# Performance work log

Hardware: AMD Instinct MI355X
Metric: run time of the kernel (lower is better)

The kernel has to match this reference:

```python
import math
import jax
import jax.numpy as jnp
from jax import lax

D_MODEL = 1024
BATCH = 8
SEQ = 4096
DEPTH = 2

HEAD_DIM = 64
N_MIXERS = 4
HEADS_PER_MIXER = D_MODEL // (N_MIXERS * HEAD_DIM)
MIX_WIDTH = N_MIXERS * HEADS_PER_MIXER * HEAD_DIM
A_HEADS = HEADS_PER_MIXER
DILATED_BRANCHES = ((128, 1), (512, 4), (2048, 16))
B_Q_HEADS = HEADS_PER_MIXER
B_KV_HEADS = HEADS_PER_MIXER // 2
B_GROUP = B_Q_HEADS // B_KV_HEADS
B_RADIUS = 128
C_HEADS = HEADS_PER_MIXER
C_QK_DIM = HEAD_DIM // 2
C_V_DIM = HEAD_DIM
D_HEADS = HEADS_PER_MIXER
D_Q_RANK = 3 * D_MODEL // 8
D_KV_RANK = D_MODEL // 8
D_NOPE_DIM = HEAD_DIM
D_ROPE_DIM = HEAD_DIM // 2
D_V_DIM = HEAD_DIM
ROPE_THETA = 10000.0
N_ALIBI_HEADS = A_HEADS + B_Q_HEADS + C_HEADS
QUERY_BLOCK = 128
D_FF = ((8 * D_MODEL + 767) // 768) * 256
A_IN = 3 * A_HEADS * HEAD_DIM
B_IN = (B_Q_HEADS + 2 * B_KV_HEADS) * HEAD_DIM
C_IN = C_HEADS * (4 * C_QK_DIM + C_V_DIM)
D_IN = D_Q_RANK + D_KV_RANK + D_ROPE_DIM
IN_WIDTH = A_IN + B_IN + C_IN + D_IN
IN_SPLITS = (A_IN, A_IN + B_IN, A_IN + B_IN + C_IN)
RMS_EPS = 1e-6
NEG_INF = -1e30
LAMBDA_STD = 0.1


def _rms_norm(x, g, eps=RMS_EPS):
    xf = x.astype(jnp.float32)
    y = xf * lax.rsqrt(jnp.mean(xf * xf, axis=-1, keepdims=True) + eps)
    return (y * g.astype(jnp.float32)).astype(x.dtype)


def _alibi_slopes():
    j = jnp.arange(1, N_ALIBI_HEADS + 1, dtype=jnp.float32)
    return jnp.exp2(-8.0 * j / N_ALIBI_HEADS)


def _rope_tables(pos):
    half = D_ROPE_DIM // 2
    inv = jnp.power(ROPE_THETA, -jnp.arange(half, dtype=jnp.float32) / half)
    ang = pos[..., None] * inv
    return jnp.cos(ang), jnp.sin(ang)


def _rope(x, cos, sin):
    half = x.shape[-1] // 2
    xf = x.astype(jnp.float32)
    x1, x2 = xf[..., :half], xf[..., half:]
    return jnp.concatenate([x1 * cos - x2 * sin, x1 * sin + x2 * cos], axis=-1).astype(x.dtype)


def _halo_blocks(a, axis, blk, nb):
    T = a.shape[axis]
    pad = [(0, 0)] * a.ndim
    pad[axis] = (blk, nb * blk - T + blk)
    ap = jnp.pad(a, pad)
    ap = ap.reshape(a.shape[:axis] + (nb + 2, blk) + a.shape[axis + 1:])
    prev = lax.slice_in_dim(ap, 0, nb, axis=axis)
    cur = lax.slice_in_dim(ap, 1, nb + 1, axis=axis)
    nxt = lax.slice_in_dim(ap, 2, nb + 2, axis=axis)
    return jnp.concatenate([prev, cur, nxt], axis=axis + 1)


def _banded_attention(q, k, v, pos, slope, radius, sink=None):
    bsz, G, R, T, Dk = q.shape
    W = radius
    nb = -(-T // W)
    qb = jnp.pad(q, ((0, 0), (0, 0), (0, 0), (0, nb * W - T), (0, 0))).reshape(bsz, G, R, nb, W, Dk)
    kb = _halo_blocks(k, 2, W, nb)
    vb = _halo_blocks(v, 2, W, nb)
    qp = jnp.pad(pos, ((0, 0), (0, nb * W - T))).reshape(bsz, nb, W)
    kp = _halo_blocks(pos, 1, W, nb)
    qi = jnp.arange(nb * W).reshape(nb, W)
    ki = (jnp.arange(nb)[:, None] - 1) * W + jnp.arange(3 * W)[None, :]
    valid = ((ki[:, None, :] >= 0) & (ki[:, None, :] < T)
             & (jnp.abs(qi[:, :, None] - ki[:, None, :]) <= radius))
    dist = jnp.abs(qp[:, :, :, None] - kp[:, :, None, :])
    s = jnp.einsum('bgrnqd,bgnkd->bgrnqk', qb, kb, preferred_element_type=jnp.float32)
    s = s - slope.astype(jnp.float32)[None, :, :, None, None, None] * dist[:, None, None]
    s = jnp.where(valid, s, NEG_INF)
    m = jnp.max(s, axis=-1)
    if sink is not None:
        sk = sink.astype(jnp.float32)[None, :, :, None, None]
        m = jnp.maximum(m, sk)
    p = jnp.exp(s - m[..., None])
    den = jnp.sum(p, axis=-1)
    if sink is not None:
        den = den + jnp.exp(sk - m)
    o = jnp.einsum('bgrnqk,bgnkd->bgrnqd', p.astype(v.dtype), vb,
                   preferred_element_type=jnp.float32) / den[..., None]
    lse = m + jnp.log(den)
    o = o.reshape(bsz, G, R, nb * W, -1)[:, :, :, :T]
    lse = lse.reshape(bsz, G, R, nb * W)[..., :T]
    return o, lse


def _dilated_mixture(q, k, v, pos, slopes):
    bsz, H, T, Dh = q.shape
    outs, lses = [], []
    for window, d in DILATED_BRANCHES:
        n = T // d

        def fold(a, d=d, n=n):
            return a.reshape(bsz, H, n, d, -1).transpose(0, 3, 1, 2, 4).reshape(bsz * d, H, n, a.shape[-1])

        pf = pos.reshape(bsz, n, d).transpose(0, 2, 1).reshape(bsz * d, n)
        o, lse = _banded_attention(fold(q)[:, :, None], fold(k), fold(v), pf,
                                   slopes[:, None], window // (2 * d))
        outs.append(o[:, :, 0].reshape(bsz, d, H, n, Dh).transpose(0, 2, 3, 1, 4).reshape(bsz, H, T, Dh))
        lses.append(lse[:, :, 0].reshape(bsz, d, H, n).transpose(0, 2, 3, 1).reshape(bsz, H, T))
    wts = jax.nn.softmax(jnp.stack(lses), axis=0)
    return jnp.einsum('ibht,ibhtd->bhtd', wts, jnp.stack(outs)).astype(q.dtype)


def _query_blocks(a):
    bsz, H, T, D = a.shape
    return a.reshape(bsz, H, T // QUERY_BLOCK, QUERY_BLOCK, D).transpose(2, 0, 1, 3, 4)


def _merge_query_blocks(o):
    nq, bsz, H, Q, D = o.shape
    return o.transpose(1, 2, 0, 3, 4).reshape(bsz, H, nq * Q, D)


def _diff_attention(q1, q2, k1, k2, v, pos, slopes, lam):
    bsz, H, T, _ = q1.shape
    pb = pos.reshape(bsz, T // QUERY_BLOCK, QUERY_BLOCK).transpose(1, 0, 2)

    def block(args):
        q1b, q2b, pq = args
        bias = -slopes[None, :, None, None] * jnp.abs(pq[:, None, :, None] - pos[:, None, None, :])
        a1 = jax.nn.softmax(jnp.einsum('bhqd,bhkd->bhqk', q1b, k1, preferred_element_type=jnp.float32) + bias, axis=-1)
        a2 = jax.nn.softmax(jnp.einsum('bhqd,bhkd->bhqk', q2b, k2, preferred_element_type=jnp.float32) + bias, axis=-1)
        return jnp.einsum('bhqk,bhkd->bhqd', (a1 - lam * a2).astype(v.dtype), v,
                          preferred_element_type=jnp.float32)

    return _merge_query_blocks(lax.map(block, (_query_blocks(q1), _query_blocks(q2), pb)))


def _mla_attention(q_nope, q_rope, k_nope, k_rope, v):
    def block(args):
        qn, qr = args
        s = (jnp.einsum('bhqd,bhkd->bhqk', qn, k_nope, preferred_element_type=jnp.float32)
             + jnp.einsum('bhqd,bkd->bhqk', qr, k_rope, preferred_element_type=jnp.float32))
        p = jax.nn.softmax(s, axis=-1)
        return jnp.einsum('bhqk,bhkd->bhqd', p.astype(v.dtype), v, preferred_element_type=jnp.float32)

    return _merge_query_blocks(lax.map(block, (_query_blocks(q_nope), _query_blocks(q_rope))))


def _hybrid_token_mixer(h, pos, cos, sin, layer, w_in, sink, lq1, lk1, lq2, lk2,
                        g_diff, g_q, g_kv, w_uq, w_ukv, w_out):
    bsz, T, _ = h.shape
    slopes = _alibi_slopes()
    sl_b = slopes[:B_Q_HEADS]
    sl_c = slopes[B_Q_HEADS:B_Q_HEADS + C_HEADS]
    sl_a = slopes[B_Q_HEADS + C_HEADS:]
    z = jnp.einsum('btd,de->bte', h, w_in)
    z_a, z_b, z_c, z_d = jnp.split(z, IN_SPLITS, axis=-1)

    qa, ka, va = [t.reshape(bsz, T, A_HEADS, HEAD_DIM).transpose(0, 2, 1, 3)
                  for t in jnp.split(z_a, 3, axis=-1)]
    o_a = _dilated_mixture(qa * HEAD_DIM ** -0.5, ka, va, pos, sl_a)
    o_a = o_a.transpose(0, 2, 1, 3).reshape(bsz, T, A_HEADS * HEAD_DIM)

    qb, kb, vb = jnp.split(z_b, (B_Q_HEADS * HEAD_DIM, (B_Q_HEADS + B_KV_HEADS) * HEAD_DIM), axis=-1)
    qb = qb.reshape(bsz, T, B_KV_HEADS, B_GROUP, HEAD_DIM).transpose(0, 2, 3, 1, 4) * HEAD_DIM ** -0.5
    kb = kb.reshape(bsz, T, B_KV_HEADS, HEAD_DIM).transpose(0, 2, 1, 3)
    vb = vb.reshape(bsz, T, B_KV_HEADS, HEAD_DIM).transpose(0, 2, 1, 3)
    o_b, _ = _banded_attention(qb, kb, vb, pos, sl_b.reshape(B_KV_HEADS, B_GROUP), B_RADIUS,
                               sink.reshape(B_KV_HEADS, B_GROUP))
    o_b = o_b.transpose(0, 3, 1, 2, 4).reshape(bsz, T, B_Q_HEADS * HEAD_DIM).astype(h.dtype)

    qc, kc, vc = jnp.split(z_c, (C_HEADS * 2 * C_QK_DIM, C_HEADS * 4 * C_QK_DIM), axis=-1)
    qc = qc.reshape(bsz, T, C_HEADS, 2, C_QK_DIM).transpose(3, 0, 2, 1, 4) * C_QK_DIM ** -0.5
    kc = kc.reshape(bsz, T, C_HEADS, 2, C_QK_DIM).transpose(3, 0, 2, 1, 4)
    vc = vc.reshape(bsz, T, C_HEADS, C_V_DIM).transpose(0, 2, 1, 3)
    lam_init = 0.8 - 0.6 * math.exp(-0.3 * layer)
    f32 = jnp.float32
    lam = (jnp.exp(jnp.sum(lq1.astype(f32) * lk1.astype(f32)))
           - jnp.exp(jnp.sum(lq2.astype(f32) * lk2.astype(f32))) + lam_init)
    o_c = _diff_attention(qc[0], qc[1], kc[0], kc[1], vc, pos, sl_c, lam)
    o_c = _rms_norm(o_c, g_diff) * (1.0 - lam_init)
    o_c = o_c.transpose(0, 2, 1, 3).reshape(bsz, T, C_HEADS * C_V_DIM).astype(h.dtype)

    cq, ckv, kr = jnp.split(z_d, (D_Q_RANK, D_Q_RANK + D_KV_RANK), axis=-1)
    qd = jnp.einsum('btr,re->bte', _rms_norm(cq, g_q), w_uq).reshape(bsz, T, D_HEADS, D_NOPE_DIM + D_ROPE_DIM)
    q_nope = qd[..., :D_NOPE_DIM]
    q_rope = _rope(qd[..., D_NOPE_DIM:], cos[:, :, None], sin[:, :, None])
    kv = jnp.einsum('btr,re->bte', _rms_norm(ckv, g_kv), w_ukv).reshape(bsz, T, D_HEADS, D_NOPE_DIM + D_V_DIM)
    k_nope, v_d = kv[..., :D_NOPE_DIM], kv[..., D_NOPE_DIM:]
    k_rope = _rope(kr, cos, sin)
    d_scale = (D_NOPE_DIM + D_ROPE_DIM) ** -0.5
    o_d = _mla_attention(q_nope.transpose(0, 2, 1, 3) * d_scale, q_rope.transpose(0, 2, 1, 3) * d_scale,
                         k_nope.transpose(0, 2, 1, 3), k_rope, v_d.transpose(0, 2, 1, 3))
    o_d = o_d.transpose(0, 2, 1, 3).reshape(bsz, T, D_HEADS * D_V_DIM).astype(h.dtype)

    mix = jnp.concatenate([o_a, o_b, o_c, o_d], axis=-1)
    return jnp.einsum('btm,md->btd', mix, w_out)


def _swiglu(h, w_gate_up, w_down):
    g, u = jnp.split(jnp.einsum('btd,df->btf', h, w_gate_up), 2, axis=-1)
    return jnp.einsum('btf,fd->btd', jax.nn.silu(g) * u, w_down)


def setup_inputs(seed: int = 0) -> dict:
    key = jax.random.key(seed)
    ks = jax.random.split(key, 23)
    L, D = DEPTH, D_MODEL
    f32 = jnp.float32

    def dense(k, shape, fan_in, gain=1.0):
        return gain * fan_in ** -0.5 * jax.random.normal(k, shape, f32)

    def norm_gain(k, n):
        return 1.0 + 0.05 * jax.random.normal(k, (L, n), f32)

    return {
        'x': jax.random.normal(ks[0], (BATCH, SEQ, D), f32),
        'c': jax.random.normal(ks[1], (BATCH, D), f32),
        'positions': (jax.random.randint(ks[2], (BATCH, 1), 0, SEQ, dtype=jnp.int32)
# ... rest of the reference not shown
```

## Files before the change

kernel.hip:

```cpp
#include <hip/hip_runtime.h>
#include <cstdio>
#include <cstdint>

typedef unsigned short bf16_t;
typedef unsigned u32x4 __attribute__((ext_vector_type(4)));
typedef float f32x4 __attribute__((ext_vector_type(4)));

constexpr int BATCH = 8, SEQ = 4096, DM = 1024, DEPTH = 2, M = BATCH * SEQ;
constexpr int IN_W = 2592, NZ = 2816, DFF = 2816, NGU = 5632;
constexpr int NUP = 1024, KUP = 512;
constexpr float RMS_EPS = 1e-6f;
constexpr float LOG2E = 1.4426950408889634f;
constexpr int ZA_Q = 0, ZA_K = 256, ZA_V = 512, ZB_Q = 768, ZB_K = 1024, ZB_V = 1152, ZC_Q = 1280, ZC_K = 1536, ZC_V = 1792, ZD_CQ = 2048, ZD_CKV = 2432, ZD_KR = 2560;

constexpr size_t MiB = 1u << 20;
constexpr size_t WS_CTL = 0;
constexpr size_t WS_MOD = 1 * MiB;
constexpr size_t WS_COS = 2 * MiB, WS_SIN = 4 * MiB;
constexpr size_t WS_SS = 6 * MiB;
constexpr size_t WS_YSS = 8 * MiB;
constexpr size_t WS_LSE = 10 * MiB;
constexpr size_t WS_POSF = 1 * MiB + 512 * 1024;
constexpr size_t WS_PMM = 11 * MiB + 512 * 1024;
constexpr size_t WS_W = 12 * MiB;
// ... 246 lines not shown
    __device__ __forceinline__ void run(const float (&part)[8], const pg8::Unit& u, int wr, int wc, int fr, int fq, LAS unsigned char* lds, int wid, int lane, int tid_) const {
        int tid = tid_; asm volatile("" : "+v"(tid));
        LAS float* P = (LAS float*)(lds + TAB_OFF); LAS float* S = (LAS float*)(lds + TAB_OFF + 4096);
#pragma unroll
        for (int i = 0; i < 8; ++i) { float v = part[i]; v += __shfl_xor(v, 16); v += __shfl_xor(v, 32); if (fq == 0) P[((i >> 2) * 128 + wr * 64 + (i & 3) * 16 + fr) * 4 + wc] = v; }
        asm volatile("s_waitcnt lgkmcnt(0)" ::: "memory"); __builtin_amdgcn_s_barrier(); asm volatile("" ::: "memory");
        if (wid < 4) {
            const f32x4 p4 = *(const LAS f32x4*)(P + tid * 4);
            __hip_atomic_store(slot + ((size_t)(u.pm * 256 + tid)) * 4 + u.pn, __float_as_uint((p4[0] + p4[1]) + (p4[2] + p4[3])), __ATOMIC_RELAXED, __HIP_MEMORY_SCOPE_AGENT);
            asm volatile("s_waitcnt vmcnt(0)" ::: "memory");
            if (lane == 0) __hip_atomic_fetch_add(cnt + 64 * u.pm, 1u, __ATOMIC_RELAXED, __HIP_MEMORY_SCOPE_AGENT);
        }
        if (wid == 0) {
            unsigned spins = 0;
            while ((unsigned)__builtin_amdgcn_readfirstlane(__hip_atomic_load(cnt + 64 * u.pm, __ATOMIC_RELAXED, __HIP_MEMORY_SCOPE_AGENT)) < 16u) { __builtin_amdgcn_s_sleep(2); if (++spins > (1u << 20)) break; }
            __builtin_amdgcn_fence(__ATOMIC_ACQUIRE, "agent");
        }
        asm volatile("s_waitcnt vmcnt(0) lgkmcnt(0)" ::: "memory"); __builtin_amdgcn_s_barrier(); asm volatile("" ::: "memory");
        if (wid < 4) { const unsigned* sp = slot + ((size_t)(u.pm * 256 + tid)) * 4; float t = 0.f;
#pragma unroll
            for (int k = 0; k < 4; ++k) t += __uint_as_float(__hip_atomic_load(sp + k, __ATOMIC_RELAXED, __HIP_MEMORY_SCOPE_AGENT));
            S[tid] = t; }
        asm volatile("s_waitcnt lgkmcnt(0)" ::: "memory"); __builtin_amdgcn_s_barrier(); asm volatile("" ::: "memory");
    }
};
struct EpiFused {
    static constexpr bool FUSED = true;
    const float* xin; float* xout; bf16_t* XN; const float* gpost; const float* modg; int gate_chunk; const float* gpre; const float* modn; int sc_chunk, sh_chunk; RowStat stA, stC; int do_norm;
    __device__ __forceinline__ void fused(f32x4 (&acc)[2][2][4][2], const pg8::Unit& u, int wr, int wc, int fr, int fq, LAS unsigned char* lds, int wid, int lane, int tid) const {
        int frv = fr, fqv = fq; asm volatile("" : "+v"(frv), "+v"(fqv));
        const int b = (u.pm * 256) / SEQ, rloc0 = wr * 64 + frv, colb = u.pn * 256 + wc * 32 + 8 * fqv;
        const LAS float* S = (const LAS float*)(lds + TAB_OFF + 4096);
        float part[8];
#pragma unroll
        for (int i = 0; i < 8; ++i) part[i] = sumsq8(acc[i >> 2][0][i & 3][0], acc[i >> 2][0][i & 3][1]) + sumsq8(acc[i >> 2][1][i & 3][0], acc[i >> 2][1][i & 3][1]);
        stA.run(part, u, wr, wc, fr, fq, lds, wid, lane, tid);
        { f32x4 gg[2][2];
#pragma unroll
          for (int bj = 0; bj < 2; ++bj)
#pragma unroll
            for (int n = 0; n < 2; ++n) gg[bj][n] = *(const f32x4*)(modg + (size_t)b * 6144 + gate_chunk * 1024 + colb + 128 * bj + 4 * n) * *(const f32x4*)(gpost + colb + 128 * bj + 4 * n);
#pragma unroll
          for (int ai = 0; ai < 2; ++ai)
#pragma unroll
            for (int m = 0; m < 4; ++m) { const int rl = ai * 128 + rloc0 + m * 16; const float rs = rsqrtf(S[rl] * (1.f / DM) + RMS_EPS); const size_t off = (size_t)(u.pm * 256 + rl) * DM + colb;
#pragma unroll
                for (int bj = 0; bj < 2; ++bj)
#pragma unroll
                    for (int n = 0; n < 2; ++n) { const f32x4 xo = *(const f32x4*)(xin + off + 128 * bj + 4 * n); const f32x4 xn = xo + acc[ai][bj][m][n] * (gg[bj][n] * rs); acc[ai][bj][m][n] = xn; *(f32x4*)(xout + off + 128 * bj + 4 * n) = xn; }
                asm volatile("" ::: "memory"); } }
        if (!do_norm) return;
#pragma unroll
        for (int i = 0; i < 8; ++i) part[i] = sumsq8(acc[i >> 2][0][i & 3][0], acc[i >> 2][0][i & 3][1]) + sumsq8(acc[i >> 2][1][i & 3][0], acc[i >> 2][1][i & 3][1]);
        stC.run(part, u, wr, wc, fr, fq, lds, wid, lane, tid);
        { f32x4 gs[2][2], sh[2][2];
#pragma unroll
          for (int bj = 0; bj < 2; ++bj)
#pragma unroll
            for (int n = 0; n < 2; ++n) { const int c = colb + 128 * bj + 4 * n; gs[bj][n] = *(const f32x4*)(gpre + c) * (*(const f32x4*)(modn + (size_t)b * 6144 + sc_chunk * 1024 + c) + 1.f); sh[bj][n] = *(const f32x4*)(modn + (size_t)b * 6144 + sh_chunk * 1024 + c); }
#pragma unroll
          for (int ai = 0; ai < 2; ++ai)
#pragma unroll
            for (int m = 0; m < 4; ++m) { const int rl = ai * 128 + rloc0 + m * 16; const float rs = rsqrtf(S[rl] * (1.f / DM) + RMS_EPS); const size_t off = (size_t)(u.pm * 256 + rl) * DM + colb;
#pragma unroll
                for (int bj = 0; bj < 2; ++bj) *(u32x4*)(XN + off + 128 * bj) = pack8(acc[ai][bj][m][0] * (gs[bj][0] * rs) + sh[bj][0], acc[ai][bj][m][1] * (gs[bj][1] * rs) + sh[bj][1]);
            } }
    }
};

namespace att {
constexpr int STG = 21504, OFF_V = 12288, OFF_KPOS = 20480, NBUF = 6, WSF_OFF = NBUF * STG, LDS_BYTES = WSF_OFF + 8 * 256;
constexpr float THR = 8.f;
constexpr float SKIP_T = 24.f;
constexpr int MASK_OFF = 131072 + 512;
struct Unit {
    const bf16_t* Q; int qp; const bf16_t* K1; int k1p; const bf16_t* K2; int k2p; const bf16_t* V; int vp;
    const float* posf; int r, d, n, i0, kbase, ntiles, radius;
    float slope2, m_init, l_init;
    bf16_t* O; int op; float* lse; float lam, cscale; const float* gdiff;
    int hsplit; float slope2b, m_initb;
    const float* pmm; float kn0, kn1;
};
__device__ __forceinline__ float mx3(float a, float b, float c) { return fmaxf(fmaxf(a, b), c); }
__device__ __forceinline__ s16x4 vtr(const LAS unsigned char* p) { return __builtin_bit_cast(s16x4, __builtin_amdgcn_ds_read_tr16_b64_v4i16((LAS s16x4*)p)); }
__device__ __forceinline__ float xhalf(float v, bool sum) { auto rr = __builtin_amdgcn_permlane32_swap(__float_as_uint(v), __float_as_uint(v), false, false);
    const float a = __uint_as_float(rr[0]), b = __uint_as_float(rr[1]); return sum ? a + b : fmaxf(a, b); }
__device__ __forceinline__ void glds16(const void* gsrc, unsigned lds_dst) { unsigned keep;
    asm volatile("s_mov_b32 %0, m0\n\ts_mov_b32 m0, %2\n\ts_nop 0\n\tglobal_load_lds_dwordx4 %1, off\n\ts_mov_b32 m0, %0" : "=&s"(keep) : "v"(gsrc), "s"(lds_dst) : "memory"); }
__device__ __forceinline__ void glds4(const void* gsrc, unsigned lds_dst) { unsigned keep;
    asm volatile("s_mov_b32 %0, m0\n\ts_mov_b32 m0, %2\n\ts_nop 0\n\tglobal_load_lds_dword %1, off\n\ts_mov_b32 m0, %0" : "=&s"(keep) : "v"(gsrc), "s"(lds_dst) : "memory"); }
template <int MODE>
__device__ __forceinline__ void attn_unit(const Unit& u, LAS unsigned char* lds, const int tid) {
    constexpr int DQK = (MODE == 2) ? 96 : 64, NMAP = (MODE == 1) ? 2 : 1, ND0 = DQK / 16;
    const int lane = tid & 63, r32 = lane & 31, hi = lane >> 5, wid = __builtin_amdgcn_readfirstlane(tid >> 6);
    LAS float* wsf = (LAS float*)(lds + WSF_OFF) + wid * 64;
    const int wrow = (MODE == 0 && u.hsplit) ? (wid & 3) : wid, hh = (MODE == 0 && u.hsplit) ? (wid >> 2) : 0;
    const float slope2 = (MODE == 0 && hh) ? u.slope2b : u.slope2;
    const int qi = u.i0 + 32 * wrow + r32, qtok = u.r + u.d * qi;
    bf16x8 q[ND0];
#pragma unroll
    for (int d0 = 0; d0 < ND0; ++d0) q[d0] = *(const bf16x8*)(u.Q + (size_t)qtok * u.qp + 64 * hh + 16 * d0 + 8 * hi);
    float pq = (MODE != 2) ? u.posf[qtok] : 0.f;
#pragma unroll
    for (int d0 = 0; d0 < ND0; ++d0) asm volatile("" : "+v"(q[d0]));
    asm volatile("" : "+v"(pq));
    const unsigned lds0 = (unsigned)(uintptr_t)lds;
#define ATT_LOAD(j, buf) do { const unsigned st_ = (unsigned)__builtin_amdgcn_readfirstlane((int)(lds0 + (unsigned)(buf) * STG)); \
        { int idx = u.kbase + 64 * (j) + lane; idx = idx < 0 ? 0 : (idx > u.n - 1 ? u.n - 1 : idx); const size_t tok = (size_t)(u.r + u.d * idx); \
            glds16(u.K1 + tok * u.k1p + 8 * wid, st_ + wid * 1024); \
            if (MODE == 2 && wid < 4) glds16(u.K2 + tok * u.k2p + 8 * wid, st_ + (8 + wid) * 1024); \
            if (MODE != 2 && wid == 7) glds4(u.posf + tok, st_ + OFF_KPOS); } \
        { int idx = u.kbase + 64 * (j) + 16 * (wid & 3) + (lane >> 2); idx = idx < 0 ? 0 : (idx > u.n - 1 ? u.n - 1 : idx); const size_t tok = (size_t)(u.r + u.d * idx); \
            glds16(u.V + tok * u.vp + 32 * (wid >> 2) + 8 * (lane & 3), st_ + OFF_V + wid * 1024); } } while (0)
#define ATT_STORE(buf) do { } while (0)
#define ATT_SYNC() asm volatile("s_waitcnt vmcnt(0) lgkmcnt(0)\n\ts_barrier" ::: "memory")
    float m_run[NMAP], l_run[NMAP]; f32x16 o[NMAP][2];
#pragma unroll
    for (int mp = 0; mp < NMAP; ++mp) { m_run[mp] = MODE == 2 ? 0.f : ((MODE == 0 && hh) ? u.m_initb : u.m_init); l_run[mp] = hi == 0 ? u.l_init : 0.f; o[mp][0] = f32x16{}; o[mp][1] = f32x16{}; }
    int j_lo = 0, j_hi = u.ntiles - 1;
    if (MODE == 0) { j_lo = wrow >> 1; j_hi = (32 * wrow + 31 + 2 * u.radius) >> 6; }
    constexpr int NPASS = (MODE == 1) ? 2 : 1;
    constexpr bool STAG = (MODE != 1);
    const bool late = STAG && (wid >= 4);
    bf16x8 pa[4]; bool pend = false; int bprev = 0; bool first = true;
    f32x16 negm = f32x16{};
    if (MODE == 2) { float z_ = 0.f; asm volatile("" : "+v"(z_));
#pragma unroll
        for (int r = 0; r < 16; ++r) negm[r] = z_; }
#define ATT_PV(stp, oacc) do { unsigned vbo = (unsigned)(uintptr_t)((stp) + OFF_V + ((lane >> 4) & 1) * 32 + (lane & 3) * 8 + (4 * hi + ((lane & 15) >> 2)) * 64); asm volatile("" : "+v"(vbo)); \
        const LAS unsigned char* vbm = (const LAS unsigned char*)(uintptr_t)vbo; \
        _Pragma("unroll") for (int dblk = 0; dblk < 2; ++dblk) _Pragma("unroll") for (int s4 = 0; s4 < 4; ++s4) { \
            const s16x4 lo = vtr(vbm + dblk * 4096 + s4 * 1024), hh = vtr(vbm + dblk * 4096 + s4 * 1024 + 512); \
            const bf16x8 bv = {lo[0], lo[1], lo[2], lo[3], hh[0], hh[1], hh[2], hh[3]}; \
            (oacc)[dblk] = __builtin_amdgcn_mfma_f32_32x32x16_bf16(pa[s4], bv, (oacc)[dblk], 0, 0, 0); } } while (0)
#pragma unroll 1
    for (int pass = 0; pass < NPASS; ++pass) {
        unsigned long long bm, wm;
        if (MODE == 1) {
            const unsigned long long diag = 0xFull << (u.i0 >> 6);
            if (pass == 0) { bm = diag; wm = diag; }
            else {
                float qn0, qn1, pqmin = pq, pqmax = pq;
                { float s0 = 0.f, s1 = 0.f;
#pragma unroll
                  for (int e = 0; e < 8; ++e) { const float a0 = bf2f((bf16_t)q[0][e]), a1 = bf2f((bf16_t)q[1][e]), b0 = bf2f((bf16_t)q[ND0 - 2][e]), b1 = bf2f((bf16_t)q[ND0 - 1][e]); s0 += a0 * a0 + a1 * a1; s1 += b0 * b0 + b1 * b1; }
                  s0 = xhalf(s0, true); s1 = xhalf(s1, true);
#pragma unroll
                  for (int o_ = 1; o_ < 32; o_ <<= 1) { s0 = fmaxf(s0, __shfl_xor(s0, o_)); s1 = fmaxf(s1, __shfl_xor(s1, o_)); pqmin = fminf(pqmin, __shfl_xor(pqmin, o_)); pqmax = fmaxf(pqmax, __shfl_xor(pqmax, o_)); }
                  qn0 = sqrtf(s0); qn1 = sqrtf(s1); }
                float ml0 = m_run[0], ml1 = m_run[NMAP - 1];
#pragma unroll
                for (int o_ = 1; o_ < 32; o_ <<= 1) { ml0 = fminf(ml0, __shfl_xor(ml0, o_)); ml1 = fminf(ml1, __shfl_xor(ml1, o_)); }
                const float pmn = u.pmm[2 * lane], pmx = u.pmm[2 * lane + 1];
                const float pen = u.slope2 * fmaxf(0.f, fmaxf(pmn - pqmax, pqmin - pmx));
                const bool need = (qn0 * u.kn0 - pen >= ml0 - SKIP_T) || (qn1 * u.kn1 - pen >= ml1 - SKIP_T);
                wm = __ballot(need) & ~diag;
                LAS unsigned long long* mk = (LAS unsigned long long*)(lds + MASK_OFF);
                if (lane == 0) mk[wid] = wm;
                __syncthreads();
                unsigned long long un = 0ull;
#pragma unroll
                for (int w = 0; w < 8; ++w) un |= mk[w];
                bm = ((unsigned long long)(unsigned)__builtin_amdgcn_readfirstlane((int)(un >> 32)) << 32) | (unsigned)__builtin_amdgcn_readfirstlane((int)un);
            }
        } else {
            bm = u.ntiles >= 64 ? ~0ull : ((1ull << u.ntiles) - 1ull);
            wm = bm; if (MODE == 0) wm = (j_hi >= 63 ? ~0ull : ((1ull << (j_hi + 1)) - 1ull)) & ~((1ull << j_lo) - 1ull);
        }
        if (bm == 0ull) continue;
        const bool preload = (MODE == 0) && (u.ntiles <= NBUF);
        if (preload) {
#pragma unroll 1
            for (int t = 0; t < u.ntiles; ++t) { ATT_LOAD(t, t); asm volatile("" ::: "memory"); }
        }
        int j = __builtin_ctzll(bm); bm &= bm - 1ull; int buf = 0;
        if (!preload) { ATT_LOAD(j, 0); ATT_STORE(0); }
        ATT_SYNC();
        for (;;) {
        const bool more = bm != 0ull; int jn = 0; const int bnext = buf == NBUF - 1 ? 0 : buf + 1;
        if (more) { jn = __builtin_ctzll(bm); bm &= bm - 1ull; if (!preload) ATT_LOAD(jn, bnext); }
        if (STAG && late && pend) { ATT_PV(lds + bprev * STG, o[0]); pend = false; }
        if ((wm >> j) & 1ull) {
            const LAS unsigned char* st = lds + buf * STG;
            const LAS unsigned char* kb = st + hi * 1024 + r32 * 16;
#pragma unroll
            for (int mp = 0; mp < NMAP; ++mp) {
                f32x16 p0, p1;
                constexpr int DPM = ND0 / NMAP;
#pragma unroll
                for (int dd = 0; dd < DPM; ++dd) { const int d0 = mp * DPM + dd;
                    const bf16x8 a0 = *(const LAS bf16x8*)(kb + d0 * 2048), a1 = *(const LAS bf16x8*)(kb + d0 * 2048 + 512);
                    if (dd == 0) { const f32x16 c0 = (MODE == 2) ? negm : f32x16{}; p0 = __builtin_amdgcn_mfma_f32_32x32x16_bf16(a0, q[d0], c0, 0, 0, 0); p1 = __builtin_amdgcn_mfma_f32_32x32x16_bf16(a1, q[d0], c0, 0, 0, 0); }
                    else { p0 = __builtin_amdgcn_mfma_f32_32x32x16_bf16(a0, q[d0], p0, 0, 0, 0); p1 = __builtin_amdgcn_mfma_f32_32x32x16_bf16(a1, q[d0], p1, 0, 0, 0); } }
                if (MODE != 2) {
                    unsigned sto = (unsigned)(uintptr_t)st; asm volatile("" : "+v"(sto)); const LAS unsigned char* stm = (const LAS unsigned char*)(uintptr_t)sto;
#pragma unroll
                    for (int g = 0; g < 4; ++g) {
                        const f32x4 ka = *(const LAS f32x4*)(stm + OFF_KPOS + 4 * (8 * g + 4 * hi)), kb4 = *(const LAS f32x4*)(stm + OFF_KPOS + 4 * (32 + 8 * g + 4 * hi));
#pragma unroll
                        for (int e = 0; e < 4; ++e) { const int r = 4 * g + e;
                            float s0 = p0[r] - slope2 * fabsf(pq - ka[e]), s1 = p1[r] - slope2 * fabsf(pq - kb4[e]);
                            if (MODE == 0) { const int k0 = u.kbase + 64 * j + 8 * g + 4 * hi + e, k1 = k0 + 32;
                                if ((unsigned)(k0 - qi + u.radius) > (unsigned)(2 * u.radius) || (unsigned)k0 >= (unsigned)u.n) s0 = -1e30f;
                                if ((unsigned)(k1 - qi + u.radius) > (unsigned)(2 * u.radius) || (unsigned)k1 >= (unsigned)u.n) s1 = -1e30f; }
                            p0[r] = s0; p1[r] = s1; }
                    }
                }
                float ra = mx3(p0[0], p0[1], p1[0]), rb = mx3(p0[2], p0[3], p1[1]); ra = mx3(ra, p1[2], p1[3]);
#pragma unroll
                for (int r = 4; r < 16; r += 4) { ra = mx3(ra, p0[r], p0[r + 1]); rb = mx3(rb, p0[r + 2], p0[r + 3]); ra = mx3(ra, p1[r], p1[r + 1]); rb = mx3(rb, p1[r + 2], p1[r + 3]); }
                const float rm = xhalf(fmaxf(ra, rb), false);
                float mr;
                if (MODE == 2) {
                    if (first || __any(rm > THR)) {
                        const float dl = first ? rm : fmaxf(rm, 0.f); m_run[mp] += dl;
#pragma unroll
                        for (int r = 0; r < 16; ++r) { p0[r] -= dl; p1[r] -= dl; negm[r] = -m_run[mp]; }
                        if (!first) { const float f = __builtin_amdgcn_exp2f(-dl); l_run[mp] *= f; if (hi == 0) wsf[r32] = f;
                            __builtin_amdgcn_wave_barrier();
#pragma unroll
                            for (int g = 0; g < 4; ++g) { const f32x4 f4 = *(const LAS f32x4*)(wsf + 8 * g + 4 * hi);
#pragma unroll
                                for (int e = 0; e < 4; ++e) { o[mp][0][4 * g + e] *= f4[e]; o[mp][1][4 * g + e] *= f4[e]; } }
                            __builtin_amdgcn_wave_barrier(); }
                        first = false;
                    }
                    mr = 0.f;
                } else {
                    if (__any(rm > m_run[mp] + THR)) {
                        const float mn = fmaxf(m_run[mp], rm); const float f = __builtin_amdgcn_exp2f(m_run[mp] - mn); l_run[mp] *= f; m_run[mp] = mn; if (hi == 0) wsf[r32] = f;
                        __builtin_amdgcn_wave_barrier();
#pragma unroll
                        for (int g = 0; g < 4; ++g) { const f32x4 f4 = *(const LAS f32x4*)(wsf + 8 * g + 4 * hi);
#pragma unroll
                            for (int e = 0; e < 4; ++e) { o[mp][0][4 * g + e] *= f4[e]; o[mp][1][4 * g + e] *= f4[e]; } }
                        __builtin_amdgcn_wave_barrier();
                    }
                    mr = m_run[mp];
                }
                float s = 0.f;
#pragma unroll
                for (int r = 0; r < 16; ++r) { p0[r] = __builtin_amdgcn_exp2f(MODE == 2 ? p0[r] : p0[r] - mr); p1[r] = __builtin_amdgcn_exp2f(MODE == 2 ? p1[r] : p1[r] - mr); s += p0[r] + p1[r]; }
                l_run[mp] += s;
#pragma unroll
                for (int s2 = 0; s2 < 2; ++s2) {
                    u32x4 w; w.x = cvtpk(p0[8 * s2], p0[8 * s2 + 1]); w.y = cvtpk(p0[8 * s2 + 2], p0[8 * s2 + 3]); w.z = cvtpk(p0[8 * s2 + 4], p0[8 * s2 + 5]); w.w = cvtpk(p0[8 * s2 + 6], p0[8 * s2 + 7]); pa[s2] = __builtin_bit_cast(bf16x8, w);
                    u32x4 x; x.x = cvtpk(p1[8 * s2], p1[8 * s2 + 1]); x.y = cvtpk(p1[8 * s2 + 2], p1[8 * s2 + 3]); x.z = cvtpk(p1[8 * s2 + 4], p1[8 * s2 + 5]); x.w = cvtpk(p1[8 * s2 + 6], p1[8 * s2 + 7]); pa[2 + s2] = __builtin_bit_cast(bf16x8, x); }
                if (STAG && late) { pend = true; bprev = buf; }
                else { ATT_PV(st, o[mp]); }
                if (NMAP > 1) __builtin_amdgcn_sched_barrier(0);
            }
        }
        if (!more) break;
        if (!preload) { ATT_STORE(bnext); ATT_SYNC(); }
        j = jn; buf = bnext;
        }
        if (STAG && late && pend) { ATT_PV(lds + bprev * STG, o[0]); pend = false; }
        ATT_SYNC();
    }
#undef ATT_PV
#undef ATT_LOAD
#undef ATT_STORE
#undef ATT_SYNC
    int r32v = r32, hiv = hi, widv = wrow, hhv = hh; asm volatile("" : "+v"(r32v), "+v"(hiv), "+s"(widv), "+s"(hhv));
    float lt[NMAP];
#pragma unroll
    for (int mp = 0; mp < NMAP; ++mp) lt[mp] = xhalf(l_run[mp], true);
    if (MODE == 0 && u.lse && hiv == 0) u.lse[(size_t)(u.r + u.d * (u.i0 + 32 * widv + r32v)) * 4] = m_run[0] + __builtin_amdgcn_logf(lt[0]);
    if (hiv == 0) { wsf[r32v] = 1.f / lt[0]; if (MODE == 1) wsf[32 + r32v] = u.lam / lt[NMAP - 1]; }
    __builtin_amdgcn_wave_barrier();
    float val[2][16];
#pragma unroll
    for (int g = 0; g < 4; ++g) { const f32x4 f4 = *(const LAS f32x4*)(wsf + 8 * g + 4 * hiv); f32x4 h4 = {0.f, 0.f, 0.f, 0.f}; if (MODE == 1) h4 = *(const LAS f32x4*)(wsf + 32 + 8 * g + 4 * hiv);
#pragma unroll
        for (int e = 0; e < 4; ++e) { const int r = 4 * g + e;
#pragma unroll
            for (int dblk = 0; dblk < 2; ++dblk) { float v = o[0][dblk][r] * f4[e]; if (MODE == 1) v -= o[NMAP - 1][dblk][r] * h4[e]; val[dblk][r] = v; } } }
    __builtin_amdgcn_wave_barrier();
    if (MODE == 1) {
        const float g0 = u.gdiff[r32v], g1 = u.gdiff[32 + r32v];
#pragma unroll
        for (int r = 0; r < 16; ++r) { float ss = val[0][r] * val[0][r] + val[1][r] * val[1][r];
            ss += __shfl_xor(ss, 1); ss += __shfl_xor(ss, 2); ss += __shfl_xor(ss, 4); ss += __shfl_xor(ss, 8); ss += __shfl_xor(ss, 16);
            const float rs = rsqrtf(ss * (1.f / 64.f) + RMS_EPS) * u.cscale; val[0][r] *= rs * g0; val[1][r] *= rs * g1; }
    }
#pragma unroll
    for (int r = 0; r < 16; ++r) { const int qr = u.i0 + 32 * widv + (r & 3) + 8 * (r >> 2) + 4 * hiv; const size_t tok = (size_t)(u.r + u.d * qr);
        bf16_t* op_ = u.O + tok * u.op + 64 * hhv + r32v; op_[0] = f2bf(val[0][r]); op_[32] = f2bf(val[1][r]); }
}
}
#include <hip/hip_cooperative_groups.h>
namespace cg = cooperative_groups;
constexpr int NTHREADS = 512, NWAVES = 8;
constexpr int LDS_TOTAL = 131072 + 1024 + 4096 + 1024 + 64;
constexpr int WCONV_SPLIT = 0;
constexpr int KRSPLIT = 1;
constexpr int PJ_DIV = 4;
constexpr int XQUEUE = 1;
constexpr int FUSE_E = 1;
constexpr int NPH = 2 + 8 * DEPTH;
#ifndef MK_EN
#define MK_EN 0xFFFF
#endif
#define EN(b) ((MK_EN >> (b)) & 1)
struct MKArgs { const float* in[23]; float* out; unsigned char* ws; int ph_lo, ph_hi, xmask, ymask; };

#define GAS __attribute__((address_space(1)))
constexpr int CW_KMAX = 8192;
constexpr int CW_BAR = 4096;
constexpr size_t CTL_ZERO_BYTES = 65536 + 8 * 32768;
constexpr int CW_QUEUE = 12288;
constexpr int CW_CNT = 16384;
constexpr int MISC_OFF = 131072;
#define XB_TMO      128
#define XB_XCNT(j)  (256  + 64 * (j))
#define XB_XSUB(j)  (1280 + 64 * (j))
#define XB_XGEN(j)  (2304 + 64 * (j))
#define XB_TOP      3328
#define XB_TOPGEN   3392
#define XCD_BAR_WORDS 3456
#define XB_SPIN_CAP (1u << 18)

__device__ __forceinline__ unsigned xb_ld(unsigned* p)              { return __hip_atomic_load(p, __ATOMIC_RELAXED, __HIP_MEMORY_SCOPE_AGENT); }
__device__ __forceinline__ unsigned xb_add(unsigned* p, unsigned v) { return __hip_atomic_fetch_add(p, v, __ATOMIC_RELAXED, __HIP_MEMORY_SCOPE_AGENT); }
__device__ __forceinline__ unsigned xb_xcc_id() { return (unsigned)__builtin_amdgcn_s_getreg((3 << 11) | 20) & 0xFu; }
// ... 386 lines not shown
```

Baseline: 2.766 ms.

## Fold ALiBi bias into MFMA accumulator and specialize band masking per tile side

For mode 1, the ALiBi bias minus the running max is precomputed with a fused |x| FMA and passed as the initial MFMA accumulator. A shared lazy-rescaled running max now covers both head maps, and a single fused path processes both maps together so the V fragments are loaded once. A separate per-wave lower bound (mlb) replaces m_run in the skip heuristic. For mode 0, band-mask checks are specialized by which tile edges intersect the window, so fully masked halves skip their exp computation. The changes add code size and register pressure, and carry numerical risk from the shared running max.

```diff
diff --git a/kernel.hip b/kernel.hip
--- a/kernel.hip
+++ b/kernel.hip
@@ -352,6 +352,7 @@
     const float* pmm; float kn0, kn1;
 };
 __device__ __forceinline__ float mx3(float a, float b, float c) { return fmaxf(fmaxf(a, b), c); }
+__device__ __forceinline__ float fma_abs(float a, float d, float c) { float r; asm("v_fma_f32 %0, %1, |%2|, %3" : "=v"(r) : "v"(a), "v"(d), "v"(c)); return r; }
 __device__ __forceinline__ s16x4 vtr(const LAS unsigned char* p) { return __builtin_bit_cast(s16x4, __builtin_amdgcn_ds_read_tr16_b64_v4i16((LAS s16x4*)p)); }
 __device__ __forceinline__ float xhalf(float v, bool sum) { auto rr = __builtin_amdgcn_permlane32_swap(__float_as_uint(v), __float_as_uint(v), false, false);
     const float a = __uint_as_float(rr[0]), b = __uint_as_float(rr[1]); return sum ? a + b : fmaxf(a, b); }
@@ -386,7 +387,10 @@
 #define ATT_SYNC() asm volatile("s_waitcnt vmcnt(0) lgkmcnt(0)\n\ts_barrier" ::: "memory")
     float m_run[NMAP], l_run[NMAP]; f32x16 o[NMAP][2];
 #pragma unroll
-    for (int mp = 0; mp < NMAP; ++mp) { m_run[mp] = MODE == 2 ? 0.f : ((MODE == 0 && hh) ? u.m_initb : u.m_init); l_run[mp] = hi == 0 ? u.l_init : 0.f; o[mp][0] = f32x16{}; o[mp][1] = f32x16{}; }
+    for (int mp = 0; mp < NMAP; ++mp) { m_run[mp] = MODE != 0 ? 0.f : ((MODE == 0 && hh) ? u.m_initb : u.m_init); l_run[mp] = hi == 0 ? u.l_init : 0.f; o[mp][0] = f32x16{}; o[mp][1] = f32x16{}; }
+    float mlb[NMAP];
+#pragma unroll
+    for (int mp = 0; mp < NMAP; ++mp) mlb[mp] = -1e30f;
     int j_lo = 0, j_hi = u.ntiles - 1;
     if (MODE == 0) { j_lo = wrow >> 1; j_hi = (32 * wrow + 31 + 2 * u.radius) >> 6; }
     constexpr int NPASS = (MODE == 1) ? 2 : 1;
@@ -418,7 +422,7 @@
 #pragma unroll
                   for (int o_ = 1; o_ < 32; o_ <<= 1) { s0 = fmaxf(s0, __shfl_xor(s0, o_)); s1 = fmaxf(s1, __shfl_xor(s1, o_)); pqmin = fminf(pqmin, __shfl_xor(pqmin, o_)); pqmax = fmaxf(pqmax, __shfl_xor(pqmax, o_)); }
                   qn0 = sqrtf(s0); qn1 = sqrtf(s1); }
-                float ml0 = m_run[0], ml1 = m_run[NMAP - 1];
+                float ml0 = mlb[0], ml1 = mlb[NMAP - 1];
 #pragma unroll
                 for (int o_ = 1; o_ < 32; o_ <<= 1) { ml0 = fminf(ml0, __shfl_xor(ml0, o_)); ml1 = fminf(ml1, __shfl_xor(ml1, o_)); }
                 const float pmn = u.pmm[2 * lane], pmx = u.pmm[2 * lane + 1];
@@ -450,9 +454,79 @@
         const bool more = bm != 0ull; int jn = 0; const int bnext = buf == NBUF - 1 ? 0 : buf + 1;
         if (more) { jn = __builtin_ctzll(bm); bm &= bm - 1ull; if (!preload) ATT_LOAD(jn, bnext); }
         if (STAG && late && pend) { ATT_PV(lds + bprev * STG, o[0]); pend = false; }
+        if (MODE == 1 && ((wm >> j) & 1ull)) {
+            const LAS unsigned char* st = lds + buf * STG;
+            const LAS unsigned char* kb = st + hi * 1024 + r32 * 16;
+            f32x16 bia0, bia1;
+            { const float nsl = -slope2, nref = -m_run[0];
+#pragma unroll
+              for (int g = 0; g < 4; ++g) {
+                const f32x4 ka = *(const LAS f32x4*)(st + OFF_KPOS + 4 * (8 * g + 4 * hi)), kb4 = *(const LAS f32x4*)(st + OFF_KPOS + 4 * (32 + 8 * g + 4 * hi));
+#pragma unroll
+                for (int e = 0; e < 4; ++e) { bia0[4 * g + e] = fma_abs(nsl, pq - ka[e], nref); bia1[4 * g + e] = fma_abs(nsl, pq - kb4[e], nref); } } }
+            f32x16 pA0, pA1, pB0, pB1;
+            { const bf16x8 a0 = *(const LAS bf16x8*)(kb + 0 * 2048), a1 = *(const LAS bf16x8*)(kb + 0 * 2048 + 512), b0 = *(const LAS bf16x8*)(kb + 2 * 2048), b1 = *(const LAS bf16x8*)(kb + 2 * 2048 + 512);
+              pA0 = __builtin_amdgcn_mfma_f32_32x32x16_bf16(a0, q[0], bia0, 0, 0, 0); pA1 = __builtin_amdgcn_mfma_f32_32x32x16_bf16(a1, q[0], bia1, 0, 0, 0);
+              pB0 = __builtin_amdgcn_mfma_f32_32x32x16_bf16(b0, q[ND0 - 2], bia0, 0, 0, 0); pB1 = __builtin_amdgcn_mfma_f32_32x32x16_bf16(b1, q[ND0 - 2], bia1, 0, 0, 0); }
+            { const bf16x8 a0 = *(const LAS bf16x8*)(kb + 1 * 2048), a1 = *(const LAS bf16x8*)(kb + 1 * 2048 + 512), b0 = *(const LAS bf16x8*)(kb + 3 * 2048), b1 = *(const LAS bf16x8*)(kb + 3 * 2048 + 512);
+              pA0 = __builtin_amdgcn_mfma_f32_32x32x16_bf16(a0, q[1], pA0, 0, 0, 0); pA1 = __builtin_amdgcn_mfma_f32_32x32x16_bf16(a1, q[1], pA1, 0, 0, 0);
+              pB0 = __builtin_amdgcn_mfma_f32_32x32x16_bf16(b0, q[ND0 - 1], pB0, 0, 0, 0); pB1 = __builtin_amdgcn_mfma_f32_32x32x16_bf16(b1, q[ND0 - 1], pB1, 0, 0, 0); }
+            float rmA, rmB;
+            { float ra = mx3(pA0[0], pA0[1], pA1[0]), rb = mx3(pA0[2], pA0[3], pA1[1]); ra = mx3(ra, pA1[2], pA1[3]);
+#pragma unroll
+              for (int r = 4; r < 16; r += 4) { ra = mx3(ra, pA0[r], pA0[r + 1]); rb = mx3(rb, pA0[r + 2], pA0[r + 3]); ra = mx3(ra, pA1[r], pA1[r + 1]); rb = mx3(rb, pA1[r + 2], pA1[r + 3]); }
+              rmA = xhalf(fmaxf(ra, rb), false); }
+            { float ra = mx3(pB0[0], pB0[1], pB1[0]), rb = mx3(pB0[2], pB0[3], pB1[1]); ra = mx3(ra, pB1[2], pB1[3]);
+#pragma unroll
+              for (int r = 4; r < 16; r += 4) { ra = mx3(ra, pB0[r], pB0[r + 1]); rb = mx3(rb, pB0[r + 2], pB0[r + 3]); ra = mx3(ra, pB1[r], pB1[r + 1]); rb = mx3(rb, pB1[r + 2], pB1[r + 3]); }
+              rmB = xhalf(fmaxf(ra, rb), false); }
+            mlb[0] = fmaxf(mlb[0], rmA + m_run[0]); mlb[NMAP - 1] = fmaxf(mlb[NMAP - 1], rmB + m_run[0]);
+            const float rm = fmaxf(rmA, rmB);
+            if (first || __any(rm > THR)) {
+                const float dl = first ? rm : fmaxf(rm, 0.f); m_run[0] += dl;
+#pragma unroll
+                for (int r = 0; r < 16; ++r) { pA0[r] -= dl; pA1[r] -= dl; pB0[r] -= dl; pB1[r] -= dl; }
+                if (!first) { const float f = __builtin_amdgcn_exp2f(-dl); l_run[0] *= f; l_run[NMAP - 1] *= f; if (hi == 0) wsf[r32] = f;
+                    __builtin_amdgcn_wave_barrier();
+#pragma unroll
+                    for (int g = 0; g < 4; ++g) { const f32x4 f4 = *(const LAS f32x4*)(wsf + 8 * g + 4 * hi);
+#pragma unroll
+                        for (int e = 0; e < 4; ++e) { o[0][0][4 * g + e] *= f4[e]; o[0][1][4 * g + e] *= f4[e]; o[NMAP - 1][0][4 * g + e] *= f4[e]; o[NMAP - 1][1][4 * g + e] *= f4[e]; } }
+                    __builtin_amdgcn_wave_barrier(); }
+                first = false;
+            }
+            float sA = 0.f, sB = 0.f;
+#pragma unroll
+            for (int r = 0; r < 16; ++r) { pA0[r] = __builtin_amdgcn_exp2f(pA0[r]); pA1[r] = __builtin_amdgcn_exp2f(pA1[r]); sA += pA0[r] + pA1[r]; pB0[r] = __builtin_amdgcn_exp2f(pB0[r]); pB1[r] = __builtin_amdgcn_exp2f(pB1[r]); sB += pB0[r] + pB1[r]; }
+            l_run[0] += sA; l_run[NMAP - 1] += sB;
+            bf16x8 paA[4], paB[4];
+#pragma unroll
+            for (int s2 = 0; s2 < 2; ++s2) {
+                u32x4 w; w.x = cvtpk(pA0[8 * s2], pA0[8 * s2 + 1]); w.y = cvtpk(pA0[8 * s2 + 2], pA0[8 * s2 + 3]); w.z = cvtpk(pA0[8 * s2 + 4], pA0[8 * s2 + 5]); w.w = cvtpk(pA0[8 * s2 + 6], pA0[8 * s2 + 7]); paA[s2] = __builtin_bit_cast(bf16x8, w);
+                u32x4 x; x.x = cvtpk(pA1[8 * s2], pA1[8 * s2 + 1]); x.y = cvtpk(pA1[8 * s2 + 2], pA1[8 * s2 + 3]); x.z = cvtpk(pA1[8 * s2 + 4], pA1[8 * s2 + 5]); x.w = cvtpk(pA1[8 * s2 + 6], pA1[8 * s2 + 7]); paA[2 + s2] = __builtin_bit_cast(bf16x8, x);
+                u32x4 y; y.x = cvtpk(pB0[8 * s2], pB0[8 * s2 + 1]); y.y = cvtpk(pB0[8 * s2 + 2], pB0[8 * s2 + 3]); y.z = cvtpk(pB0[8 * s2 + 4], pB0[8 * s2 + 5]); y.w = cvtpk(pB0[8 * s2 + 6], pB0[8 * s2 + 7]); paB[s2] = __builtin_bit_cast(bf16x8, y);
+                u32x4 z; z.x = cvtpk(pB1[8 * s2], pB1[8 * s2 + 1]); z.y = cvtpk(pB1[8 * s2 + 2], pB1[8 * s2 + 3]); z.z = cvtpk(pB1[8 * s2 + 4], pB1[8 * s2 + 5]); z.w = cvtpk(pB1[8 * s2 + 6], pB1[8 * s2 + 7]); paB[2 + s2] = __builtin_bit_cast(bf16x8, z); }
+            { unsigned vbo = (unsigned)(uintptr_t)(st + OFF_V + ((lane >> 4) & 1) * 32 + (lane & 3) * 8 + (4 * hi + ((lane & 15) >> 2)) * 64); asm volatile("" : "+v"(vbo));
+              const LAS unsigned char* vbm = (const LAS unsigned char*)(uintptr_t)vbo;
+#pragma unroll
+              for (int dblk = 0; dblk < 2; ++dblk)
+#pragma unroll
+                for (int s4 = 0; s4 < 4; ++s4) {
+                    const s16x4 lo = vtr(vbm + dblk * 4096 + s4 * 1024), hh2 = vtr(vbm + dblk * 4096 + s4 * 1024 + 512);
+                    const bf16x8 bv = {lo[0], lo[1], lo[2], lo[3], hh2[0], hh2[1], hh2[2], hh2[3]};
+                    o[0][dblk] = __builtin_amdgcn_mfma_f32_32x32x16_bf16(paA[s4], bv, o[0][dblk], 0, 0, 0); o[NMAP - 1][dblk] = __builtin_amdgcn_mfma_f32_32x32x16_bf16(paB[s4], bv, o[NMAP - 1][dblk], 0, 0, 0); } }
+        } else
         if ((wm >> j) & 1ull) {
             const LAS unsigned char* st = lds + buf * STG;
             const LAS unsigned char* kb = st + hi * 1024 + r32 * 16;
+            f32x16 bia0 = f32x16{}, bia1 = f32x16{};
+            if (MODE == 1) { const float nsl = -slope2, nref = -m_run[0];
+#pragma unroll
+                for (int g = 0; g < 4; ++g) {
+                    const f32x4 ka = *(const LAS f32x4*)(st + OFF_KPOS + 4 * (8 * g + 4 * hi)), kb4 = *(const LAS f32x4*)(st + OFF_KPOS + 4 * (32 + 8 * g + 4 * hi));
+#pragma unroll
+                    for (int e = 0; e < 4; ++e) { bia0[4 * g + e] = fma_abs(nsl, pq - ka[e], nref); bia1[4 * g + e] = fma_abs(nsl, pq - kb4[e], nref); } }
+            }
 #pragma unroll
             for (int mp = 0; mp < NMAP; ++mp) {
                 f32x16 p0, p1;
@@ -460,28 +534,59 @@
 #pragma unroll
                 for (int dd = 0; dd < DPM; ++dd) { const int d0 = mp * DPM + dd;
                     const bf16x8 a0 = *(const LAS bf16x8*)(kb + d0 * 2048), a1 = *(const LAS bf16x8*)(kb + d0 * 2048 + 512);
-                    if (dd == 0) { const f32x16 c0 = (MODE == 2) ? negm : f32x16{}; p0 = __builtin_amdgcn_mfma_f32_32x32x16_bf16(a0, q[d0], c0, 0, 0, 0); p1 = __builtin_amdgcn_mfma_f32_32x32x16_bf16(a1, q[d0], c0, 0, 0, 0); }
+                    if (dd == 0) { const f32x16 c0 = (MODE == 2) ? negm : ((MODE == 1) ? bia0 : f32x16{}), c1 = (MODE == 2) ? negm : ((MODE == 1) ? bia1 : f32x16{}); p0 = __builtin_amdgcn_mfma_f32_32x32x16_bf16(a0, q[d0], c0, 0, 0, 0); p1 = __builtin_amdgcn_mfma_f32_32x32x16_bf16(a1, q[d0], c1, 0, 0, 0); }
                     else { p0 = __builtin_amdgcn_mfma_f32_32x32x16_bf16(a0, q[d0], p0, 0, 0, 0); p1 = __builtin_amdgcn_mfma_f32_32x32x16_bf16(a1, q[d0], p1, 0, 0, 0); } }
-                if (MODE != 2) {
+                int side = 0;
+                if (MODE == 0) {
                     unsigned sto = (unsigned)(uintptr_t)st; asm volatile("" : "+v"(sto)); const LAS unsigned char* stm = (const LAS unsigned char*)(uintptr_t)sto;
-#pragma unroll
-                    for (int g = 0; g < 4; ++g) {
-                        const f32x4 ka = *(const LAS f32x4*)(stm + OFF_KPOS + 4 * (8 * g + 4 * hi)), kb4 = *(const LAS f32x4*)(stm + OFF_KPOS + 4 * (32 + 8 * g + 4 * hi));
-#pragma unroll
-                        for (int e = 0; e < 4; ++e) { const int r = 4 * g + e;
-                            float s0 = p0[r] - slope2 * fabsf(pq - ka[e]), s1 = p1[r] - slope2 * fabsf(pq - kb4[e]);
-                            if (MODE == 0) { const int k0 = u.kbase + 64 * j + 8 * g + 4 * hi + e, k1 = k0 + 32;
-                                if ((unsigned)(k0 - qi + u.radius) > (unsigned)(2 * u.radius) || (unsigned)k0 >= (unsigned)u.n) s0 = -1e30f;
-                                if ((unsigned)(k1 - qi + u.radius) > (unsigned)(2 * u.radius) || (unsigned)k1 >= (unsigned)u.n) s1 = -1e30f; }
-                            p0[r] = s0; p1[r] = s1; }
-                    }
+                    int lo_t = 0, hi_t = 0;
+                    if (MODE == 0) { const int kt0 = u.kbase + 64 * j, qlo = u.i0 + 32 * wrow, bse = kt0 + 4 * hi;
+                        const int lo_e = qi - u.radius, hi_e = qi + u.radius;
+                        lo_t = (lo_e > 0 ? lo_e : 0) - bse; hi_t = (hi_e < u.n - 1 ? hi_e : u.n - 1) - bse;
+                        const int lo_w = qlo + 31 - u.radius, hi_w = qlo + u.radius;
+                        const int lo_max = (lo_w > 0 ? lo_w : 0) - kt0, lo_min = ((lo_w - 31) > 0 ? (lo_w - 31) : 0) - kt0 - 4;
+                        const int hi_min = (hi_w < u.n - 1 ? hi_w : u.n - 1) - kt0 - 4, hi_max = ((hi_w + 31) < u.n - 1 ? (hi_w + 31) : u.n - 1) - kt0;
+                        if (lo_max > 0) side |= (lo_max <= 32) ? 1 : ((lo_min > 27) ? 2 : 3);
+                        if (hi_min < 59) side |= (hi_min >= 27) ? 4 : ((hi_max < 32) ? 8 : 12); }
+#define ATT_BIAS(MASKEXPR0, MASKEXPR1) _Pragma("unroll") for (int g = 0; g < 4; ++g) { \
+                        const f32x4 ka = *(const LAS f32x4*)(stm + OFF_KPOS + 4 * (8 * g + 4 * hi)), kb4 = *(const LAS f32x4*)(stm + OFF_KPOS + 4 * (32 + 8 * g + 4 * hi)); \
+                        _Pragma("unroll") for (int e = 0; e < 4; ++e) { const int r = 4 * g + e, c = 8 * g + e; (void)c; \
+                            float s0 = p0[r] - slope2 * fabsf(pq - ka[e]), s1 = p1[r] - slope2 * fabsf(pq - kb4[e]); \
+                            if (MASKEXPR0) s0 = -1e30f; if (MASKEXPR1) s1 = -1e30f; \
+                            p0[r] = s0; p1[r] = s1; } }
+                    if (MODE != 0 || side == 0) { ATT_BIAS(false, false) }
+                    else if (side == 1) { ATT_BIAS(c < lo_t, false) }
+                    else if (side == 2) { ATT_BIAS(true, c + 32 < lo_t) }
+                    else if (side == 4) { ATT_BIAS(false, c + 32 > hi_t) }
+                    else if (side == 8) { ATT_BIAS(c > hi_t, true) }
+                    else { ATT_BIAS(c < lo_t || c > hi_t, c + 32 < lo_t || c + 32 > hi_t) }
+#undef ATT_BIAS
                 }
                 float ra = mx3(p0[0], p0[1], p1[0]), rb = mx3(p0[2], p0[3], p1[1]); ra = mx3(ra, p1[2], p1[3]);
 #pragma unroll
                 for (int r = 4; r < 16; r += 4) { ra = mx3(ra, p0[r], p0[r + 1]); rb = mx3(rb, p0[r + 2], p0[r + 3]); ra = mx3(ra, p1[r], p1[r + 1]); rb = mx3(rb, p1[r + 2], p1[r + 3]); }
                 const float rm = xhalf(fmaxf(ra, rb), false);
                 float mr;
-                if (MODE == 2) {
+                if (MODE == 1) {
+                    mlb[mp] = fmaxf(mlb[mp], rm + m_run[0]);
+                    if (first || __any(rm > THR)) {
+                        const float dl = first ? rm : fmaxf(rm, 0.f); m_run[0] += dl;
+#pragma unroll
+                        for (int r = 0; r < 16; ++r) { p0[r] -= dl; p1[r] -= dl; }
+                        if (mp == 0) {
+#pragma unroll
+                            for (int r = 0; r < 16; ++r) { bia0[r] -= dl; bia1[r] -= dl; } }
+                        if (!first) { const float f = __builtin_amdgcn_exp2f(-dl); l_run[0] *= f; l_run[NMAP - 1] *= f; if (hi == 0) wsf[r32] = f;
+                            __builtin_amdgcn_wave_barrier();
+#pragma unroll
+                            for (int g = 0; g < 4; ++g) { const f32x4 f4 = *(const LAS f32x4*)(wsf + 8 * g + 4 * hi);
+#pragma unroll
+                                for (int e = 0; e < 4; ++e) { o[0][0][4 * g + e] *= f4[e]; o[0][1][4 * g + e] *= f4[e]; o[NMAP - 1][0][4 * g + e] *= f4[e]; o[NMAP - 1][1][4 * g + e] *= f4[e]; } }
+                            __builtin_amdgcn_wave_barrier(); }
+                        first = false;
+                    }
+                    mr = 0.f;
+                } else if (MODE == 2) {
                     if (first || __any(rm > THR)) {
                         const float dl = first ? rm : fmaxf(rm, 0.f); m_run[mp] += dl;
 #pragma unroll
@@ -509,8 +614,17 @@
                     mr = m_run[mp];
                 }
                 float s = 0.f;
-#pragma unroll
-                for (int r = 0; r < 16; ++r) { p0[r] = __builtin_amdgcn_exp2f(MODE == 2 ? p0[r] : p0[r] - mr); p1[r] = __builtin_amdgcn_exp2f(MODE == 2 ? p1[r] : p1[r] - mr); s += p0[r] + p1[r]; }
+                if (MODE == 0 && ((side & 3) == 2 || (side & 12) == 8)) {
+                    if ((side & 3) == 2) {
+#pragma unroll
+                        for (int r = 0; r < 16; ++r) { p0[r] = 0.f; p1[r] = __builtin_amdgcn_exp2f(p1[r] - mr); s += p1[r]; } }
+                    else {
+#pragma unroll
+                        for (int r = 0; r < 16; ++r) { p1[r] = 0.f; p0[r] = __builtin_amdgcn_exp2f(p0[r] - mr); s += p0[r]; } }
+                } else {
+#pragma unroll
+                for (int r = 0; r < 16; ++r) { p0[r] = __builtin_amdgcn_exp2f(MODE != 0 ? p0[r] : p0[r] - mr); p1[r] = __builtin_amdgcn_exp2f(MODE != 0 ? p1[r] : p1[r] - mr); s += p0[r] + p1[r]; }
+                }
                 l_run[mp] += s;
 #pragma unroll
                 for (int s2 = 0; s2 < 2; ++s2) {
```

After: 2.697 ms (median of 2 runs). 1.03x faster.
